# Performance work log

Measured on AMD Instinct MI355X. Metric: run time of the kernel, lower is better.

Reference implementation:

```python
import math
import jax
import jax.numpy as jnp
from jax import lax

D_MODEL = 1024
BATCH = 1
SEQ = 16384
DEPTH = 4
DEC_BATCH = 32
DEC_SEQ = 64

CHUNK = 64
EPS = 1e-6
N_BRANCH = 3
D_FF = 4 * D_MODEL

A_HEADS = 4
A_DK = 128
A_DV = 128
A_KW = A_HEADS * A_DK
A_VW = A_HEADS * A_DV
A_BLOCK = 32

B_WIDTH = 512
B_BLOCKS = 8
B_BW = B_WIDTH // B_BLOCKS
B_CONV = 4
RG_C = 8.0

C_HEADS = 4
C_DK = 128
C_DV = 128
C_KW = C_HEADS * C_DK
C_VW = C_HEADS * C_DV
C_QKV = 2 * C_KW + C_VW
C_CONV = 4
C_BLOCK = CHUNK

IN_SIZES = (A_KW, A_KW, A_VW, A_VW, B_WIDTH, B_WIDTH, C_QKV, C_VW, C_HEADS, C_HEADS, N_BRANCH * D_MODEL)
D_IN = 2 * A_KW + 2 * A_VW + 2 * B_WIDTH + C_QKV + C_VW + 2 * C_HEADS + N_BRANCH * D_MODEL


def split_points():
    pts, acc = [], 0
    for s in IN_SIZES[:-1]:
        acc += s
        pts.append(acc)
    return pts


def rms_norm(x, w):
    xf = x.astype(jnp.float32)
    y = xf * lax.rsqrt(jnp.mean(xf * xf, axis=-1, keepdims=True) + EPS)
    return (y * w.astype(jnp.float32)).astype(x.dtype)


def l2_norm(x):
    return x * lax.rsqrt(jnp.sum(x * x, axis=-1, keepdims=True) + EPS)


def causal_dwconv(x, prev, w):
    width = w.shape[0]
    t = x.shape[1]
    xp = jnp.concatenate([prev.astype(x.dtype), x], axis=1)
    y = xp[:, 0:t] * w[0]
    for j in range(1, width):
        y = y + xp[:, j:j + t] * w[j]
    return y, xp[:, t:]


def to_blocks(a, block):
    b, t = a.shape[:2]
    n = -(-t // block)
    a = jnp.pad(a, [(0, 0), (0, n * block - t)] + [(0, 0)] * (a.ndim - 2))
    a = a.reshape((b, n, block) + a.shape[2:])
    perm = (1, 0, 3, 2) + tuple(range(4, a.ndim))
    return a.transpose(perm)


def from_blocks(o, t):
    n, b, h, l, d = o.shape
    return o.transpose(1, 0, 3, 2, 4).reshape(b, n * l, h, d)[:, :t]


def hgrn2_core(q, k, v, logf, s0):
    t = q.shape[1]
    qb, kb, vb, gb = (to_blocks(a, A_BLOCK) for a in (q, k, v, logf))
    incl = jnp.tril(jnp.ones((A_BLOCK, A_BLOCK), dtype=bool))

    def step(s, inp):
        q_i, k_i, v_i, g_i = inp
        b = jnp.cumsum(g_i, axis=2)
        diff = b[:, :, :, None, :] - b[:, :, None, :, :]
        decay = jnp.exp(jnp.where(incl[:, :, None], diff, -jnp.inf))
        attn = jnp.einsum('bhtk,bhsk,bhtsk->bhts', q_i, k_i, decay)
        o = jnp.einsum('bhts,bhsv->bhtv', attn, v_i) + jnp.einsum('bhtk,bhkv->bhtv', q_i * jnp.exp(b), s)
        b_last = b[:, :, -1:, :]
        s = jnp.exp(b_last)[:, :, 0, :, None] * s + jnp.einsum('bhsk,bhsv->bhkv', k_i * jnp.exp(b_last - b), v_i)
        return s, o

    s, o = lax.scan(step, s0.astype(jnp.float32), (qb, kb, vb, gb))
    return from_blocks(o, t), s


def gdn_core(q, k, v, g, beta, s0):
    t = q.shape[1]
    qb, kb, vb = (to_blocks(a, C_BLOCK) for a in (q, k, v))
    gb, bb = to_blocks(g, C_BLOCK), to_blocks(beta, C_BLOCK)
    gc = jnp.cumsum(gb, axis=-1)
    incl = jnp.tril(jnp.ones((C_BLOCK, C_BLOCK), dtype=bool))
    strict = jnp.tril(jnp.ones((C_BLOCK, C_BLOCK), dtype=bool), -1)
    decay = jnp.exp(jnp.where(incl, gc[..., :, None] - gc[..., None, :], -jnp.inf))
    k_beta = kb * bb[..., None]
    a_mat = jnp.where(strict, jnp.einsum('nbhtk,nbhsk->nbhts', k_beta, kb) * decay, 0.0)
    eye = jnp.eye(C_BLOCK, dtype=jnp.float32)
    t_mat = lax.linalg.triangular_solve(eye + a_mat, jnp.broadcast_to(eye, a_mat.shape),
                                        left_side=True, lower=True, unit_diagonal=True)
    u = jnp.einsum('nbhts,nbhsv->nbhtv', t_mat, vb * bb[..., None])
    w = jnp.einsum('nbhts,nbhsk->nbhtk', t_mat, k_beta * jnp.exp(gc)[..., None])
    qk = jnp.where(incl, jnp.einsum('nbhtk,nbhsk->nbhts', qb, kb) * decay, 0.0)

    def step(s, inp):
        q_i, k_i, u_i, w_i, g_i, qk_i = inp
        v_new = u_i - jnp.einsum('bhtk,bhkv->bhtv', w_i, s)
        o = (jnp.einsum('bhtk,bhkv->bhtv', q_i * jnp.exp(g_i)[..., None], s)
             + jnp.einsum('bhts,bhsv->bhtv', qk_i, v_new))
        g_last = g_i[..., -1:]
        s = (s * jnp.exp(g_last)[..., None]
             + jnp.einsum('bhtk,bhtv->bhkv', k_i * jnp.exp(g_last - g_i)[..., None], v_new))
        return s, o

    s, o = lax.scan(step, s0.astype(jnp.float32), (qb, kb, u, w, gc, qk))
    return from_blocks(o, t), s


def rg_lru(x, h0, w_a, b_a, w_x, b_x, lam, first):
    f32 = jnp.float32
    b, t, _ = x.shape
    xf = x.astype(f32)
    xb = xf.reshape(b, t, B_BLOCKS, B_BW)
    r = jax.nn.sigmoid(jnp.einsum('btnc,ncd->btnd', xb, w_a.astype(f32)).reshape(b, t, B_WIDTH) + b_a.astype(f32))
    i = jax.nn.sigmoid(jnp.einsum('btnc,ncd->btnd', xb, w_x.astype(f32)).reshape(b, t, B_WIDTH) + b_x.astype(f32))
    log_a = -RG_C * r * jax.nn.softplus(-lam.astype(f32))
    a = jnp.exp(log_a)
    mult = jnp.sqrt(-jnp.expm1(2.0 * log_a))
    if first:
        mult = mult.at[:, 0].set(1.0)
    u = mult * i * xf
    u = u.at[:, 0].add(a[:, 0] * h0.astype(f32))

    def combine(e1, e2):
        return e1[0] * e2[0], e2[0] * e1[1] + e2[1]

    _, h = lax.associative_scan(combine, (a, u), axis=1)
    return h, h[:, -1]


def trunk_layer(x, states, p, lb, first):
    f32 = jnp.float32
    s_a, h_b, conv_b, s_c, conv_c = states
    bsz, t, _ = x.shape
    h = rms_norm(x, p['pre_mix'])
    z = h @ p['w_in']
    (za_q, za_f, za_i, za_g, zb_x, zb_g, zc_qkv, zc_g, zc_beta, zc_alpha, z_merge) = jnp.split(z, split_points(), axis=-1)

    qa = jax.nn.silu(za_q.astype(f32)).reshape(bsz, t, A_HEADS, A_DK)
    zf = za_f.astype(f32)
    lbf = lb.astype(f32)
    logf = jnp.logaddexp(jnp.log(lbf), jnp.log1p(-lbf) + jax.nn.log_sigmoid(zf))
    ka = (1.0 - lbf) * jax.nn.sigmoid(-zf)
    va = za_i.astype(f32).reshape(bsz, t, A_HEADS, A_DV)
    oa, s_a_new = hgrn2_core(qa, ka.reshape(bsz, t, A_HEADS, A_DK), va, logf.reshape(bsz, t, A_HEADS, A_DK), s_a)
    oa = rms_norm(oa, p['a_norm']) * jax.nn.silu(za_g.astype(f32)).reshape(bsz, t, A_HEADS, A_DV)
    oa = oa.reshape(bsz, t, A_VW).astype(x.dtype)

    xb_c, conv_b_new = causal_dwconv(zb_x, conv_b, p['b_conv_w'])
    xb_c = xb_c + p['b_conv_b']
    hb, h_b_new = rg_lru(xb_c, h_b, p['b_gate_a_w'], p['b_gate_a_b'], p['b_gate_x_w'], p['b_gate_x_b'], p['b_lambda'], first)
    ob = (jax.nn.gelu(zb_g.astype(f32)) * hb).astype(x.dtype)

    qkv, conv_c_new = causal_dwconv(zc_qkv, conv_c, p['c_conv_w'])
    qkv = jax.nn.silu(qkv.astype(f32))
    qc, kc, vc = jnp.split(qkv, [C_KW, 2 * C_KW], axis=-1)
    qc = l2_norm(qc.reshape(bsz, t, C_HEADS, C_DK)) * (C_DK ** -0.5)
    kc = l2_norm(kc.reshape(bsz, t, C_HEADS, C_DK))
    vc = vc.reshape(bsz, t, C_HEADS, C_DV)
    beta = jax.nn.sigmoid(zc_beta.astype(f32))
    gdec = -jnp.exp(p['c_a_log'].astype(f32)) * jax.nn.softplus(zc_alpha.astype(f32) + p['c_dt_bias'].astype(f32))
    oc, s_c_new = gdn_core(qc, kc, vc, gdec, beta, s_c)
    oc = rms_norm(oc, p['c_norm']) * jax.nn.silu(zc_g.astype(f32)).reshape(bsz, t, C_HEADS, C_DV)
    oc = oc.reshape(bsz, t, C_VW).astype(x.dtype)

    gates = jax.nn.sigmoid(z_merge.astype(f32)).reshape(bsz, t, N_BRANCH, D_MODEL).astype(x.dtype)
    merged = (gates[:, :, 0] * (oa @ p['w_br_a']) + gates[:, :, 1] * (ob @ p['w_br_b'])
              + gates[:, :, 2] * (oc @ p['w_br_c']))
    x = x + rms_norm(merged @ p['w_out'], p['post_mix'])

    h2 = rms_norm(x, p['pre_mlp'])
    m = jnp.square(jax.nn.relu(h2 @ p['w_up'])) @ p['w_down']
    x = x + rms_norm(m, p['post_mlp'])
    new = (s_a_new, h_b_new, conv_b_new, s_c_new, conv_c_new)
    return x, tuple(n.astype(o.dtype) for n, o in zip(new, states))


def setup_inputs(seed: int = 0) -> dict:
    key = jax.random.key(seed)
    ks = jax.random.split(key, 32)
    f32 = jnp.float32

    def nrm(k, shape, scale):
        return scale * jax.random.normal(k, shape, f32)

    def gain(k, shape):
        return 1.0 + 0.02 * jax.random.normal(k, shape, f32)

    u = jax.random.uniform(ks[20], (DEPTH, B_WIDTH), f32, 0.9, 0.999)
    a_base = u ** (1.0 / RG_C)
    b_lambda = jnp.log(a_base) - jnp.log1p(-a_base)
    c_a_log = jnp.log(jax.random.uniform(ks[22], (DEPTH, C_HEADS), f32, 1.0, 16.0))
    dt = jnp.exp(jax.random.uniform(ks[23], (DEPTH, C_HEADS), f32, math.log(1e-3), math.log(1e-1)))
    c_dt_bias = dt + jnp.log(-jnp.expm1(-dt))
    return {
        'x_prompt': nrm(ks[0], (BATCH, SEQ, D_MODEL), 1.0),
        'x_sample': nrm(ks[1], (DEC_BATCH, DEC_SEQ, D_MODEL), 1.0),
        'state_hgrn': nrm(ks[2], (DEPTH, DEC_BATCH, A_HEADS, A_DK, A_DV), 0.5),
        'state_rglru': nrm(ks[3], (DEPTH, DEC_BATCH, B_WIDTH), 0.5),
        'state_rglru_conv': nrm(ks[4], (DEPTH, DEC_BATCH, B_CONV - 1, B_WIDTH), 1.0),
        'state_gdn': nrm(ks[5], (DEPTH, DEC_BATCH, C_HEADS, C_DK, C_DV), 0.1),
        'state_gdn_conv': nrm(ks[6], (DEPTH, DEC_BATCH, C_CONV - 1, C_QKV), 1.0),
        'lb_raw': nrm(ks[7], (DEPTH, A_KW), 0.1),
        'norm_pre_mix': gain(ks[8], (DEPTH, D_MODEL)),
        'norm_post_mix': gain(ks[9], (DEPTH, D_MODEL)),
        'norm_pre_mlp': gain(ks[10], (DEPTH, D_MODEL)),
        'norm_post_mlp': gain(ks[11], (DEPTH, D_MODEL)),
        'w_in': nrm(ks[12], (DEPTH, D_MODEL, D_IN), D_MODEL ** -0.5),
        'a_norm': gain(ks[13], (DEPTH, A_DV)),
        'b_conv_w': nrm(ks[14], (DEPTH, B_CONV, B_WIDTH), 0.5),
        'b_conv_b': nrm(ks[15], (DEPTH, B_WIDTH), 0.01),
        'b_gate_a_w': nrm(ks[16], (DEPTH, B_BLOCKS, B_BW, B_BW), B_BW ** -0.5),
        'b_gate_a_b': nrm(ks[17], (DEPTH, B_WIDTH), 0.01),
        'b_gate_x_w': nrm(ks[18], (DEPTH, B_BLOCKS, B_BW, B_BW), B_BW ** -0.5),
        'b_gate_x_b': nrm(ks[19], (DEPTH, B_WIDTH), 0.01),
# ... rest of the reference not shown
```

## Files before the change

### kernel.hip

```cpp
#include <hip/hip_runtime.h>
#include <hip/hip_cooperative_groups.h>
#include <cstdio>
namespace cg = cooperative_groups;

#ifndef MULTI_LAUNCH
#define MULTI_LAUNCH 0
#endif

typedef unsigned short u16;
typedef __attribute__((ext_vector_type(8))) short bf16x8;
typedef __attribute__((ext_vector_type(4))) float f32x4;
typedef __attribute__((ext_vector_type(4))) unsigned int u32x4;

constexpr int D = 1024, NTOK = 18432, TP = 16384, NCHUNK = 288, DEPTH = 4, DFF = 4096;
constexpr int DIN = 8200, ZS = 8320;
constexpr int ZA_Q = 0, ZA_F = 512, ZA_I = 1024, ZA_G = 1536, ZB_X = 2048, ZB_G = 2560, ZC_Q = 3072, ZC_V = 4096,
              ZC_G = 4608, ZC_BETA = 5120, ZC_ALPHA = 5124, Z_MERGE = 5128;
constexpr float EPS = 1e-6f;

constexpr size_t O_YP = 0, O_YS = 16777216, O_PH = 18874368, O_PR = 19136512, O_PRC = 19138560, O_PG = 19144704,
                 O_PGC = 19406848, O_SH = 19425280, O_SR = 27813888, O_SRC = 27879424, O_SG = 28076032, O_SGC = 36464640;

constexpr size_t WS_Z = 0;
constexpr size_t WS_WB = WS_Z + (size_t)NTOK * ZS * 2;
// ... 49 lines not shown
  const u16* pb = b + r * ldb + q * 8;
#pragma unroll
  for (int k = 0; k < K; k += 32) {
    bf16x8 af = *(const bf16x8*)(pa + k);
    bf16x8 bf = *(const bf16x8*)(pb + k);
    acc = __builtin_amdgcn_mfma_f32_16x16x32_bf16(af, bf, acc, 0, 0, 0);
  }
  return acc;
}

constexpr int BM = 128, BK = 64, LDT = 72;
constexpr int SMEM_BYTES = 75776;

template <int NJ>
__device__ __forceinline__ void gemm_tile(u16* smem, const u16* __restrict__ A, int lda, const u16* __restrict__ Bt,
                                          int ldb, int K, int m0, int n0, f32x4 (&acc)[4][NJ]) {
  OPAQUE_TID(tid);
  const int lane = tid & 63, wid = tid >> 6, wr = wid >> 1, wc = wid & 1, fr = lane & 15, fq = lane >> 4;
#pragma unroll
  for (int i = 0; i < 4; i++)
#pragma unroll
    for (int j = 0; j < NJ; j++) acc[i][j] = (f32x4){0.f, 0.f, 0.f, 0.f};
  const int lrow = tid >> 3, lc8 = (tid & 7) * 8;
  const u16* ga = A + (size_t)(m0 + lrow) * lda + lc8;
  const u16* gb = Bt + (size_t)(n0 + lrow) * ldb + lc8;
  u32x4 ra[4], rb[NJ];
#pragma unroll
  for (int i = 0; i < 4; i++) {
    ra[i] = *(const u32x4*)(ga + (size_t)i * 32 * lda);
    if (i < NJ) rb[i] = *(const u32x4*)(gb + (size_t)i * 32 * ldb);
  }
#pragma unroll
  for (int i = 0; i < 4; i++) {
    *(u32x4*)(smem + (lrow + i * 32) * LDT + lc8) = ra[i];
    if (i < NJ) *(u32x4*)(smem + BM * LDT + (lrow + i * 32) * LDT + lc8) = rb[i];
  }
  __syncthreads();
  const int nk = K / BK;
  for (int kt = 0; kt < nk; kt++) {
    const int cur = kt & 1;
    const bool more = (kt + 1 < nk);
    if (more) {
      ga += BK; gb += BK;
#pragma unroll
      for (int i = 0; i < 4; i++) {
        ra[i] = *(const u32x4*)(ga + (size_t)i * 32 * lda);
        if (i < NJ) rb[i] = *(const u32x4*)(gb + (size_t)i * 32 * ldb);
      }
    }
    const u16* a = smem + cur * 2 * BM * LDT + (wr * 64 + fr) * LDT + fq * 8;
    const u16* b = smem + cur * 2 * BM * LDT + BM * LDT + (wc * 16 * NJ + fr) * LDT + fq * 8;
#pragma unroll
    for (int ks = 0; ks < 2; ks++) {
      bf16x8 af[4], bf[NJ];
#pragma unroll
      for (int i = 0; i < 4; i++) {
        af[i] = *(const bf16x8*)(a + i * 16 * LDT + ks * 32);
        if (i < NJ) bf[i] = *(const bf16x8*)(b + i * 16 * LDT + ks * 32);
      }
#pragma unroll
      for (int i = 0; i < 4; i++)
#pragma unroll
        for (int j = 0; j < NJ; j++) acc[i][j] = __builtin_amdgcn_mfma_f32_16x16x32_bf16(af[i], bf[j], acc[i][j], 0, 0, 0);
    }
    if (more) {
      u16* sa = smem + (cur ^ 1) * 2 * BM * LDT;
#pragma unroll
      for (int i = 0; i < 4; i++) {
        *(u32x4*)(sa + (lrow + i * 32) * LDT + lc8) = ra[i];
        if (i < NJ) *(u32x4*)(sa + BM * LDT + (lrow + i * 32) * LDT + lc8) = rb[i];
      }
    }
    __syncthreads();
  }
}

__device__ __forceinline__ void tile_coords(int tile, int NT, int& mt, int& nt) {
  const int band = tile / (8 * NT), within = tile % (8 * NT);
  mt = band * 8 + (within & 7);
  nt = within >> 3;
}

__device__ __forceinline__ void gemm_phase(u16* smem, const u16* A, int lda, const u16* Bt, int ldb, int N, int K, u16* C, int ldc, int EPI) {
  const int NT = N / 128, MT = NTOK / 128;
  OPAQUE_TID(tid);
  const int lane = tid & 63, wid = tid >> 6, wr = wid >> 1, wc = wid & 1, fr = lane & 15, fq = lane >> 4;
  for (int tile = blockIdx.x; tile < MT * NT; tile += gridDim.x) {
    int mt, nt;
    tile_coords(tile, NT, mt, nt);
    f32x4 acc[4][4];
    gemm_tile<4>(smem, A, lda, Bt, ldb, K, mt * 128, nt * 128, acc);
#pragma unroll
    for (int i = 0; i < 4; i++)
#pragma unroll
      for (int j = 0; j < 4; j++)
#pragma unroll
        for (int e = 0; e < 4; e++) {
          const int row = mt * 128 + wr * 64 + i * 16 + fq * 4 + e, col = nt * 128 + wc * 64 + j * 16 + fr;
          float v = acc[i][j][e];
          if (EPI == 1) { v = fmaxf(v, 0.f); v = v * v; }
          C[(size_t)row * ldc + col] = f2bf(v);
        }
  }
}

__device__ __forceinline__ void glds16(const void* gsrc, unsigned lds_dst) {
  unsigned keep;
  asm volatile("s_mov_b32 %0, m0\n\ts_mov_b32 m0, %2\n\ts_nop 0\n\tglobal_load_lds_dwordx4 %1, off\n\ts_mov_b32 m0, %0"
               : "=&s"(keep) : "v"(gsrc), "s"(lds_dst) : "memory");
}

constexpr int BMB = 288, LDB_ = 40, STG = (BMB + 128) * LDB_;
constexpr int STGG = (BMB + 128) * 32;
__device__ __forceinline__ void gemm_big_phase(u16* smem, const u16* __restrict__ A, int lda, const u16* __restrict__ Bt, int ldb,
                                               int N, int K, u16* C, int ldc, int EPI) {
  const int NT = N / 128, MT = NTOK / BMB;
  OPAQUE_TID(tid);
  const int lane = tid & 63, wid = tid >> 6, wr = wid >> 1, wc = wid & 1, fr = lane & 15, fq = lane >> 4;
  const int nmc = (NT + 7) >> 3;
  const bool xcd_order = (gridDim.x == 512);
  const int nwork = xcd_order ? 8 * nmc * 64 : MT * NT;
  for (int w = blockIdx.x; w < nwork; w += gridDim.x) {
    int mt, nt;
    if (xcd_order) {
      const int q = (w >> 9) * 8 + (w & 7), slot = (w >> 3) & 63;
      mt = (q & 7) * 8 + (slot & 7); nt = (q >> 3) * 8 + (slot >> 3);
      if (nt >= NT) continue;
    } else {
      tile_coords(w, NT, mt, nt);
    }
    const int m0 = mt * BMB, n0 = nt * 128;
    f32x4 acc[9][4];
#pragma unroll
    for (int i = 0; i < 9; i++)
#pragma unroll
      for (int j = 0; j < 4; j++) acc[i][j] = (f32x4){0.f, 0.f, 0.f, 0.f};
    const int gl_row = lane >> 2, gl_c = (lane & 3) ^ ((lane >> 4) & 3);
    const unsigned oA = ((unsigned)(m0 + gl_row) * (unsigned)lda + gl_c * 8) * 2u;
    const unsigned oB = ((unsigned)(n0 + gl_row) * (unsigned)ldb + gl_c * 8) * 2u;
    const char* Ab = (const char*)A; const char* Bb = (const char*)Bt;
    const int pc = fq ^ (fr >> 2);
    const int nk = K / 32;
    const int uw = __builtin_amdgcn_readfirstlane(wid);
    const unsigned lds0 = (unsigned)__builtin_amdgcn_readfirstlane((int)(unsigned)(size_t)smem);
#define GG_STAGE(st_, kt_) do { \
      _Pragma("unroll") \
      for (int k_ = 0; k_ < 5; k_++) { \
        const int a_ = uw + 4 * k_; \
        if (a_ < 18) glds16(Ab + (oA + (unsigned)((16 * a_) * lda + (kt_) * 32) * 2u), lds0 + (unsigned)(((st_) * STGG + a_ * 512) * 2)); \
      } \
      _Pragma("unroll") \
      for (int k_ = 0; k_ < 2; k_++) { \
        const int b_ = uw + 4 * k_; \
        glds16(Bb + (oB + (unsigned)((16 * b_) * ldb + (kt_) * 32) * 2u), lds0 + (unsigned)(((st_) * STGG + 9216 + b_ * 512) * 2)); \
      } \
    } while (0)
    GG_STAGE(0, 0);
    asm volatile("s_waitcnt vmcnt(0)" ::: "memory");
    __syncthreads();
    for (int kt = 0; kt < nk; kt++) {
      const int cur = kt & 1;
      if (kt + 1 < nk) GG_STAGE(cur ^ 1, kt + 1);
      const u16* a = smem + cur * STGG + (wr * 144 + fr) * 32 + pc * 8;
      const u16* b = smem + cur * STGG + 9216 + (wc * 64 + fr) * 32 + pc * 8;
      bf16x8 bf[4];
#pragma unroll
      for (int j = 0; j < 4; j++) bf[j] = *(const bf16x8*)(b + j * 512);
#pragma unroll
      for (int i = 0; i < 9; i++) {
        const bf16x8 af = *(const bf16x8*)(a + i * 512);
#pragma unroll
        for (int j = 0; j < 4; j++) acc[i][j] = __builtin_amdgcn_mfma_f32_16x16x32_bf16(af, bf[j], acc[i][j], 0, 0, 0);
      }
      __builtin_amdgcn_sched_barrier(0);
      asm volatile("s_waitcnt vmcnt(0)" ::: "memory");
      __syncthreads();
    }
    {
      u16* scr = smem + STGG + wid * 16 * 72;
#pragma unroll
      for (int i = 0; i < 9; i++) {
#pragma unroll
        for (int j = 0; j < 4; j++)
#pragma unroll
          for (int e = 0; e < 4; e++) {
            float v = acc[i][j][e];
            if (EPI == 1) { v = fmaxf(v, 0.f); v = v * v; }
            scr[(fq * 4 + e) * 72 + j * 16 + fr] = f2bf(v);
          }
#pragma unroll
        for (int h = 0; h < 2; h++) {
          const int rr = h * 8 + (lane >> 3), cc = (lane & 7) * 8;
          const u32x4 v = *(const u32x4*)(scr + rr * 72 + cc);
          *(u32x4*)(C + (size_t)(m0 + wr * 144 + i * 16 + rr) * ldc + n0 + wc * 64 + cc) = v;
        }
      }
    }
  }
}

__device__ __forceinline__ void merge_phase(u16* smem, const Params& p) {
  const u16* z = (const u16*)(p.ws + WS_Z);
  const u16* wb = (const u16*)(p.ws + WS_WB) + WB_BR;
  const u16* ru = (const u16*)(p.ws + WS_RU);
  u16* H = (u16*)(p.ws + WS_H);
  const int NT = 8, MT = NTOK / 128;
  OPAQUE_TID(tid);
  const int lane = tid & 63, wid = tid >> 6, wr = wid >> 1, wc = wid & 1, fr = lane & 15, fq = lane >> 4;
  const int lrow = tid >> 3, lc8 = (tid & 7) * 8;
  for (int tile = blockIdx.x; tile < MT * NT; tile += gridDim.x) {
    int mt, nt;
    tile_coords(tile, NT, mt, nt);
    const int m0 = mt * 128, n0 = nt * 128;
    f32x4 tot[4][4], acc[4][4];
#pragma unroll
    for (int i = 0; i < 4; i++)
#pragma unroll
      for (int j = 0; j < 4; j++) { tot[i][j] = (f32x4){0.f, 0.f, 0.f, 0.f}; acc[i][j] = tot[i][j]; }
    u32x4 ra[4], rb[4];
    unsigned gv[4][4][2];
#define MG_LOAD(it_) do { \
      const int sg_ = (it_) >> 3, kk_ = (it_) & 7; \
      const u16* A_ = (sg_ == 0) ? z + ZA_I : (sg_ == 1) ? ru : z + ZC_V; \
      const int lda_ = (sg_ == 1) ? 512 : ZS; \
      const u16* ga_ = A_ + (size_t)(m0 + lrow) * lda_ + kk_ * 64 + lc8; \
      const u16* gb_ = wb + (size_t)sg_ * 1024 * 512 + (size_t)(n0 + lrow) * 512 + kk_ * 64 + lc8; \
      _Pragma("unroll") \
      for (int i = 0; i < 4; i++) ra[i] = *(const u32x4*)(ga_ + (size_t)i * 32 * lda_); \
      _Pragma("unroll") \
      for (int i = 0; i < 4; i++) rb[i] = *(const u32x4*)(gb_ + (size_t)i * 32 * 512); \
    } while (0)
#define MG_STORE(st_) do { \
      u16* sa_ = smem + (st_) * 2 * BM * LDT; \
      _Pragma("unroll") \
      for (int i = 0; i < 4; i++) *(u32x4*)(sa_ + (lrow + i * 32) * LDT + lc8) = ra[i]; \
      _Pragma("unroll") \
      for (int i = 0; i < 4; i++) *(u32x4*)(sa_ + BM * LDT + (lrow + i * 32) * LDT + lc8) = rb[i]; \
    } while (0)
    MG_LOAD(0);
    MG_STORE(0);
    __syncthreads();
    for (int it = 0; it < 24; it++) {
      const int cur = it & 1, sg = it >> 3, kk = it & 7;
      if (kk == 0) {
#pragma unroll
        for (int i = 0; i < 4; i++)
#pragma unroll
          for (int j = 0; j < 4; j++) {
            const u16* gp = z + (size_t)(m0 + wr * 64 + i * 16 + fq * 4) * ZS + Z_MERGE + sg * 1024 + n0 + wc * 64 + j * 16 + fr;
            gv[i][j][0] = (unsigned)gp[0] | ((unsigned)gp[ZS] << 16);
            gv[i][j][1] = (unsigned)gp[2 * ZS] | ((unsigned)gp[3 * ZS] << 16);
          }
      }
      if (it + 1 < 24) MG_LOAD(it + 1);
      const u16* a = smem + cur * 2 * BM * LDT + (wr * 64 + fr) * LDT + fq * 8;
      const u16* b = smem + cur * 2 * BM * LDT + BM * LDT + (wc * 64 + fr) * LDT + fq * 8;
#pragma unroll
      for (int ks = 0; ks < 2; ks++) {
        bf16x8 af[4], bf[4];
#pragma unroll
        for (int i = 0; i < 4; i++) af[i] = *(const bf16x8*)(a + i * 16 * LDT + ks * 32);
#pragma unroll
        for (int j = 0; j < 4; j++) bf[j] = *(const bf16x8*)(b + j * 16 * LDT + ks * 32);
#pragma unroll
        for (int i = 0; i < 4; i++)
#pragma unroll
          for (int j = 0; j < 4; j++) acc[i][j] = __builtin_amdgcn_mfma_f32_16x16x32_bf16(af[i], bf[j], acc[i][j], 0, 0, 0);
      }
      if (it + 1 < 24) MG_STORE(cur ^ 1);
      if (kk == 7) {
#pragma unroll
        for (int i = 0; i < 4; i++)
#pragma unroll
          for (int j = 0; j < 4; j++) {
            tot[i][j][0] += sigm(bf2f((u16)(gv[i][j][0] & 0xffff))) * acc[i][j][0];
            tot[i][j][1] += sigm(bf2f((u16)(gv[i][j][0] >> 16))) * acc[i][j][1];
            tot[i][j][2] += sigm(bf2f((u16)(gv[i][j][1] & 0xffff))) * acc[i][j][2];
            tot[i][j][3] += sigm(bf2f((u16)(gv[i][j][1] >> 16))) * acc[i][j][3];
            acc[i][j] = (f32x4){0.f, 0.f, 0.f, 0.f};
          }
      }
      __syncthreads();
    }
#pragma unroll
    for (int i = 0; i < 4; i++)
#pragma unroll
      for (int j = 0; j < 4; j++)
#pragma unroll
        for (int e = 0; e < 4; e++) {
          const int row = m0 + wr * 64 + i * 16 + fq * 4 + e, col = n0 + wc * 64 + j * 16 + fr;
          H[(size_t)row * 1024 + col] = f2bf(tot[i][j][e]);
        }
  }
}

__device__ __forceinline__ void merge_big_phase(u16* smem, const Params& p) {
  const u16* z = (const u16*)(p.ws + WS_Z);
  const u16* wb = (const u16*)(p.ws + WS_WB) + WB_BR;
  const u16* ru = (const u16*)(p.ws + WS_RU);
  u16* H = (u16*)(p.ws + WS_H);
  const int NT = 8, MT = NTOK / BMB;
  OPAQUE_TID(tid);
  const int lane = tid & 63, wid = tid >> 6, wr = wid >> 1, wc = wid & 1, fr = lane & 15, fq = lane >> 4;
  const int lrow = tid >> 2, lc8 = (tid & 3) * 8;
  for (int tile = blockIdx.x; tile < MT * NT; tile += gridDim.x) {
    int mt, nt;
    tile_coords(tile, NT, mt, nt);
    const int m0 = mt * BMB, n0 = nt * 128;
    f32x4 acc[9][4];
#pragma unroll
    for (int i = 0; i < 9; i++)
#pragma unroll
      for (int j = 0; j < 4; j++) acc[i][j] = (f32x4){0.f, 0.f, 0.f, 0.f};
    u32x4 ra[5], rb[2];
#define MB_LOAD() do { \
      _Pragma("unroll") \
      for (int i = 0; i < 4; i++) ra[i] = *(const u32x4*)(ga + (size_t)i * 64 * lda); \
      if (tid < 128) ra[4] = *(const u32x4*)(ga + (size_t)256 * lda); \
      _Pragma("unroll") \
      for (int i = 0; i < 2; i++) rb[i] = *(const u32x4*)(gb + (size_t)i * 64 * 512); \
    } while (0)
#define MB_STORE(stg_) do { \
      u16* sa_ = smem + (stg_) * STG; \
      _Pragma("unroll") \
      for (int i = 0; i < 4; i++) *(u32x4*)(sa_ + (lrow + i * 64) * LDB_ + lc8) = ra[i]; \
      if (tid < 128) *(u32x4*)(sa_ + (lrow + 256) * LDB_ + lc8) = ra[4]; \
      _Pragma("unroll") \
      for (int i = 0; i < 2; i++) *(u32x4*)(sa_ + (BMB + lrow + i * 64) * LDB_ + lc8) = rb[i]; \
    } while (0)
#define MB_GSTRIP_LOAD(G_, i_) do { \
        int t_ = tid; asm volatile("" : "+v"(t_)); \
        const int ln_ = t_ & 63, wd_ = t_ >> 6; \
        _Pragma("unroll") \
        for (int h = 0; h < 2; h++) { \
          const int rr = h * 8 + (ln_ >> 3), cc = (ln_ & 7) * 8; \
          nv[h] = *(const u32x4*)(z + (size_t)(m0 + (wd_ >> 1) * 144 + (i_) * 16 + rr) * ZS + Z_MERGE + (G_) * 1024 + n0 + (wd_ & 1) * 64 + cc); \
        } \
      } while (0)
#define MB_GATE(G_, INV) do { \
      u32x4 nv[2]; \
      MB_GSTRIP_LOAD(G_, 0); \
      _Pragma("unroll") \
      for (int i = 0; i < 9; i++) { \
        int t_ = tid; asm volatile("" : "+v"(t_));     \
        const int ln_ = t_ & 63, wd_ = t_ >> 6, fr_ = ln_ & 15, fq_ = ln_ >> 4; \
        u16* scr_ = smem + 2 * STG + wd_ * 16 * 72; \
        _Pragma("unroll") \
        for (int h = 0; h < 2; h++) { \
          const int rr = h * 8 + (ln_ >> 3), cc = (ln_ & 7) * 8; \
          *(u32x4*)(scr_ + rr * 72 + cc) = nv[h]; \
        } \
        if (i + 1 < 9) MB_GSTRIP_LOAD(G_, i + 1);     \
        _Pragma("unroll") \
        for (int j = 0; j < 4; j++) \
        _Pragma("unroll") \
          for (int e = 0; e < 4; e++) { \
            const float x_ = 1.f + __expf(-bf2f(scr_[(fq_ * 4 + e) * 72 + j * 16 + fr_])); \
            acc[i][j][e] *= (INV) ? x_ : __frcp_rn(x_); \
          } \
      } \
    } while (0)
    int lda = ZS;
    const u16* ga = z + ZA_I + (size_t)(m0 + lrow) * ZS + lc8;
    const u16* gb = wb + (size_t)(n0 + lrow) * 512 + lc8;
    MB_LOAD();
    MB_STORE(0);
    __syncthreads();
#pragma unroll 1
    for (int it = 0; it < 48; it++) {
      const int cur = it & 1;
      const bool more = (it + 1 < 48);
      if (more) {
        if (((it + 1) & 15) == 0) {
          const int sg_ = (it + 1) >> 4;
          lda = (sg_ == 1) ? 512 : ZS;
          ga = ((sg_ == 1) ? ru : z + ZC_V) + (size_t)(m0 + lrow) * lda + lc8;
          gb = wb + (size_t)sg_ * 1024 * 512 + (size_t)(n0 + lrow) * 512 + lc8;
        } else {
          ga += 32; gb += 32;
        }
        MB_LOAD();
      }
      const u16* a = smem + cur * STG + (wr * 144 + fr) * LDB_ + fq * 8;
      const u16* b = smem + cur * STG + (BMB + wc * 64 + fr) * LDB_ + fq * 8;
      bf16x8 bf[4];
#pragma unroll
      for (int j = 0; j < 4; j++) bf[j] = *(const bf16x8*)(b + j * 16 * LDB_);
#pragma unroll
      for (int i = 0; i < 9; i++) {
        const bf16x8 af = *(const bf16x8*)(a + i * 16 * LDB_);
#pragma unroll
        for (int j = 0; j < 4; j++) acc[i][j] = __builtin_amdgcn_mfma_f32_16x16x32_bf16(af, bf[j], acc[i][j], 0, 0, 0);
      }
      if (more) MB_STORE(cur ^ 1);
      if ((it & 15) == 15) {
        const int sg = it >> 4, napply = (sg < 2) ? 2 : 1;
#pragma unroll 1
        for (int q = 0; q < napply; q++) { MB_GATE(sg + q, q); }
      }
      __syncthreads();
    }
    {
#pragma unroll
      for (int i = 0; i < 9; i++) {
        int t_ = tid; asm volatile("" : "+v"(t_));
        const int ln_ = t_ & 63, wd_ = t_ >> 6, fr_ = ln_ & 15, fq_ = ln_ >> 4;
        u16* scr_ = smem + 2 * STG + wd_ * 16 * 72;
#pragma unroll
        for (int j = 0; j < 4; j++)
#pragma unroll
          for (int e = 0; e < 4; e++) scr_[(fq_ * 4 + e) * 72 + j * 16 + fr_] = f2bf(acc[i][j][e]);
#pragma unroll
        for (int h = 0; h < 2; h++) {
          const int rr = h * 8 + (ln_ >> 3), cc = (ln_ & 7) * 8;
          const u32x4 v = *(const u32x4*)(scr_ + rr * 72 + cc);
          *(u32x4*)(H + (size_t)(m0 + (wd_ >> 1) * 144 + i * 16 + rr) * 1024 + n0 + (wd_ & 1) * 64 + cc) = v;
        }
      }
    }
  }
}

__device__ __forceinline__ void conv_w_tile(float* sm, const float* __restrict__ W, int K, int N, u16* Wt, int kt, int nt) {
  OPAQUE_TID(tid);
  const int lane = tid & 63, wid = tid >> 6;
  const int n = nt * 64 + lane;
#pragma unroll
  for (int i = 0; i < 16; i++) {
    const int k = wid * 16 + i;
    sm[lane * 65 + k] = (n < N) ? W[(size_t)(kt * 64 + k) * N + n] : 0.f;
  }
  __syncthreads();
  const int nn = tid >> 2, ks = (tid & 3) * 16;
  const float* s = sm + nn * 65 + ks;
  uint4 o0, o1;
  o0.x = pack2(s[0], s[1]); o0.y = pack2(s[2], s[3]); o0.z = pack2(s[4], s[5]); o0.w = pack2(s[6], s[7]);
  o1.x = pack2(s[8], s[9]); o1.y = pack2(s[10], s[11]); o1.z = pack2(s[12], s[13]); o1.w = pack2(s[14], s[15]);
  u16* dst = Wt + (size_t)(nt * 64 + nn) * K + kt * 64 + ks;
  *(uint4*)dst = o0;
  *(uint4*)(dst + 8) = o1;
  __syncthreads();
}

__device__ __forceinline__ void wconv_phase(u16* smem, const Params& p, int l) {
  float* sm = (float*)smem;
  u16* wb = (u16*)(p.ws + WS_WB);
  const int total = 2080 + 384 + 256 + 1024 + 1024;
  for (int t = blockIdx.x; t < total; t += gridDim.x) {
    const float* src; u16* dst; int K, N, kt, nt;
    if (t < 2080) {
      src = opq(p.w_in) + (size_t)l * 1024 * DIN; K = 1024; N = DIN; dst = wb + WB_IN; kt = t / 130; nt = t % 130;
    } else if (t < 2080 + 384) {
      const int u = t - 2080, br = u / 128, v = u % 128;
      src = (br == 0 ? opq(p.w_br_a) : br == 1 ? opq(p.w_br_b) : opq(p.w_br_c)) + (size_t)l * 512 * 1024;
      K = 512; N = 1024; dst = wb + WB_BR + (size_t)br * 1024 * 512; kt = v / 16; nt = v % 16;
    } else if (t < 2080 + 384 + 256) {
      const int u = t - 2464;
      src = opq(p.w_out) + (size_t)l * 1024 * 1024; K = 1024; N = 1024; dst = wb + WB_OUT; kt = u / 16; nt = u % 16;
    } else if (t < 2080 + 384 + 256 + 1024) {
      const int u = t - 2720;
      src = opq(p.w_up) + (size_t)l * 1024 * 4096; K = 1024; N = 4096; dst = wb + WB_UP; kt = u / 64; nt = u % 64;
    } else {
      const int u = t - 3744;
      src = opq(p.w_down) + (size_t)l * 4096 * 1024; K = 4096; N = 1024; dst = wb + WB_DN; kt = u / 16; nt = u % 16;
    }
    conv_w_tile(sm, src, K, N, dst, kt, nt);
  }
}

__device__ __forceinline__ float wave_sum(float v) {
#pragma unroll
  for (int o = 32; o >= 1; o >>= 1) v += __shfl_xor(v, o);
  return v;
}

__device__ __forceinline__ void rowpass_phase(const Params& p, bool from_input, const u16* Y, const float* postw, const float* prew, u16* H) {
  OPAQUE_TID(tid);
  const int lane = tid & 63, wid = tid >> 6;
  const float* xpr = opq(p.x_prompt); const float* xsa = opq(p.x_sample); const float* xo = opq((const float*)p.out);
  const int stride = gridDim.x * 4;
  for (int row0 = blockIdx.x * 4 + wid; row0 < NTOK; row0 += 3 * stride) {
    float xv[3][16], yv[3][16];
#pragma unroll
    for (int k = 0; k < 3; k++) {
      const int row = min(row0 + k * stride, NTOK - 1);
      const float* xin = from_input ? (row < TP ? xpr + (size_t)row * D : xsa + (size_t)(row - TP) * D) : xo + (size_t)row * D;
#pragma unroll
      for (int i = 0; i < 4; i++) {
        const float4 v = *(const float4*)(xin + lane * 4 + i * 256);
        xv[k][i * 4] = v.x; xv[k][i * 4 + 1] = v.y; xv[k][i * 4 + 2] = v.z; xv[k][i * 4 + 3] = v.w;
      }
      if (Y) {
#pragma unroll
        for (int i = 0; i < 4; i++) {
          const uint2 v = *(const uint2*)(Y + (size_t)row * D + lane * 4 + i * 256);
          yv[k][i * 4] = bf2f((u16)(v.x & 0xffff)); yv[k][i * 4 + 1] = bf2f((u16)(v.x >> 16));
          yv[k][i * 4 + 2] = bf2f((u16)(v.y & 0xffff)); yv[k][i * 4 + 3] = bf2f((u16)(v.y >> 16));
        }
      }
    }
#pragma unroll
    for (int k = 0; k < 3; k++) {
      const int row = row0 + k * stride;
      if (row < NTOK) {
        if (Y) {
          float ss = 0.f;
#pragma unroll
          for (int i = 0; i < 16; i++) ss += yv[k][i] * yv[k][i];
          ss = wave_sum(ss);
          const float r = rsqrtf(ss * (1.f / D) + EPS);
#pragma unroll
          for (int i = 0; i < 4; i++) {
            const float4 w = *(const float4*)(postw + lane * 4 + i * 256);
            xv[k][i * 4] += yv[k][i * 4] * r * w.x; xv[k][i * 4 + 1] += yv[k][i * 4 + 1] * r * w.y;
            xv[k][i * 4 + 2] += yv[k][i * 4 + 2] * r * w.z; xv[k][i * 4 + 3] += yv[k][i * 4 + 3] * r * w.w;
          }
        }
        if (Y || from_input) {
#pragma unroll
          for (int i = 0; i < 4; i++)
            *(float4*)(p.out + (size_t)row * D + lane * 4 + i * 256) =
                make_float4(xv[k][i * 4], xv[k][i * 4 + 1], xv[k][i * 4 + 2], xv[k][i * 4 + 3]);
        }
        if (prew) {
          float ss = 0.f;
#pragma unroll
          for (int i = 0; i < 16; i++) ss += xv[k][i] * xv[k][i];
          ss = wave_sum(ss);
          const float r = rsqrtf(ss * (1.f / D) + EPS);
#pragma unroll
          for (int i = 0; i < 4; i++) {
            const float4 w = *(const float4*)(prew + lane * 4 + i * 256);
            uint2 o;
            o.x = pack2(xv[k][i * 4] * r * w.x, xv[k][i * 4 + 1] * r * w.y);
            o.y = pack2(xv[k][i * 4 + 2] * r * w.z, xv[k][i * 4 + 3] * r * w.w);
            *(uint2*)(H + (size_t)row * D + lane * 4 + i * 256) = o;
          }
        }
      }
    }
  }
}

__device__ __forceinline__ void hgrn_prep(u16* smem, const Params& p, int l, int c, int hd) {
  u16* z = (u16*)(p.ws + WS_Z);
  u16* sq = smem;
  u16* skt = smem + 64 * 136;
  u16* skh = smem + 2 * 64 * 136;
  float* sd = (float*)(smem + 3 * 64 * 136);
  OPAQUE_TID(tid);
  const int lane = tid & 63, wid = tid >> 6, fr = lane & 15, fq = lane >> 4;
  const int tok0 = c * 64;
  {
    const int hb = tid >> 7, ch = tid & 127, col = hd * 128 + ch;
    float lbv = 0.f;
    if (l > 0) {
      const float r0 = p.lb_raw[col], r1 = p.lb_raw[512 + col], r2 = p.lb_raw[1024 + col], r3 = p.lb_raw[1536 + col];
      const float m = fmaxf(fmaxf(r0, r1), fmaxf(r2, r3));
      const float e0 = __expf(r0 - m), e1 = __expf(r1 - m), e2 = __expf(r2 - m), e3 = __expf(r3 - m);
      const float inv = 1.f / (e0 + e1 + e2 + e3);
      lbv = e1 * inv;
      if (l > 1) lbv += e2 * inv;
      if (l > 2) lbv += e3 * inv;
    }
    {
      u32x4 rq[4], rf[4];
#pragma unroll
      for (int i = 0; i < 4; i++) {
        const int idx = tid + i * 256, row = idx >> 4, c8 = (idx & 15) * 8;
        rq[i] = *(const u32x4*)(z + (size_t)(tok0 + row) * ZS + ZA_Q + hd * 128 + c8);
        rf[i] = *(const u32x4*)(z + (size_t)(tok0 + row) * ZS + ZA_F + hd * 128 + c8);
      }
#pragma unroll
      for (int i = 0; i < 4; i++) {
        const int idx = tid + i * 256, row = idx >> 4, c8 = (idx & 15) * 8;
        *(u32x4*)(sq + row * 136 + c8) = rq[i];
        *(u32x4*)(skt + row * 136 + c8) = rf[i];
      }
    }
    __syncthreads();
    float bb[32];
    float run = 0.f;
#pragma unroll
    for (int t = 0; t < 32; t++) {
      const float zf = bf2f(skt[(hb * 32 + t) * 136 + ch]);
      const float f = lbv + (1.f - lbv) * sigm(zf);
      const float logf = (lbv > 0.f) ? __logf(f) : (fminf(zf, 0.f) - __logf(1.f + __expf(-fabsf(zf))));
      run += logf;
      bb[t] = run;
    }
    const float blast = run;
#pragma unroll
    for (int t = 0; t < 32; t++) {
      const int o = (hb * 32 + t) * 136 + ch;
      const float zq = bf2f(sq[o]), zf = bf2f(skt[o]);
      const float qv = silu(zq), kv = (1.f - lbv) * sigm(-zf);
      sq[o] = f2bf(qv * __expf(bb[t]));
      skt[o] = f2bf(kv * __expf(fminf(-bb[t], 80.f)));
      skh[o] = f2bf(kv * __expf(blast - bb[t]));
    }
    sd[hb * 128 + ch] = __expf(blast);
  }
  __syncthreads();
  {
    u16* qk = (u16*)(p.ws + WS_HQK);
    const int ti = wid;
    for (int si = 0; si < 4; si++) {
      f32x4 acc = (f32x4){0.f, 0.f, 0.f, 0.f};
      const bool upper = (ti < 2 && si >= 2);
      const bool cross = (ti >= 2 && si < 2);
      if (!upper && !((ti >> 1) == (si >> 1) && si > ti))
        acc = mma_lds_<128>(lane, sq + ti * 16 * 136, 136, (cross ? skh : skt) + si * 16 * 136, 136, acc);
#pragma unroll
      for (int e = 0; e < 4; e++) {
        const int t = ti * 16 + fq * 4 + e, s = si * 16 + fr;
        float v = acc[e];
        if (!cross && s > t) v = 0.f;
        qk[(size_t)(tok0 + t) * 256 + hd * 64 + s] = f2bf(v);
      }
    }
  }
  {
#pragma unroll 4
    for (int i = 0; i < 32; i++) {
      const int e = tid + i * 256, t = e >> 7, ch = e & 127;
      float v = bf2f(sq[t * 136 + ch]);
      if (t >= 32) v *= sd[ch];
      z[(size_t)(tok0 + t) * ZS + ZA_Q + hd * 128 + ch] = f2bf(v);
    }
    u16* kpt = (u16*)(p.ws + WS_HKPT) + (size_t)(c * 4 + hd) * 128 * 64;
#pragma unroll 4
    for (int i = 0; i < 32; i++) {
      const int e = tid + i * 256, dk = e >> 6, t = e & 63;
      float v = bf2f(skh[t * 136 + dk]);
      if (t < 32) v *= sd[128 + dk];
      kpt[dk * 64 + t] = f2bf(v);
    }
    if (tid < 128) ((float*)(p.ws + WS_HDA))[c * 512 + hd * 128 + tid] = sd[tid] * sd[128 + tid];
  }
  __syncthreads();
}

__device__ __forceinline__ void gdn_prep(u16* smem, const Params& p, int l, int c, int hd) {
  const u16* z = (const u16*)(p.ws + WS_Z);
  u16* sq = smem;
  u16* sk = smem + 64 * 136;
  u16* sv = smem + 2 * 64 * 136;
  float* sAm = (float*)(smem + 3 * 64 * 136);
  float* sgc = sAm + 64 * 68;
  float* sbeta = sgc + 64;
  OPAQUE_TID(tid);
  const int lane = tid & 63, wid = tid >> 6, fr = lane & 15, fq = lane >> 4;
  const int tok0 = c * 64;
  const bool first = (c == 0) || (c >= 256);
  const int sb = c - 256;
  u16* sraw = (u16*)sAm;
  u32x4 rraw[3][5];
#pragma unroll
  for (int part = 0; part < 3; part++)
#pragma unroll
    for (int i = 0; i < 5; i++) {
      const int idx = tid + i * 256, row = idx >> 4, c8 = (idx & 15) * 8, rr = row - 3;
      const int colq = part * 512 + hd * 128 + c8;
      u32x4 v = (u32x4){0u, 0u, 0u, 0u};
      if (idx < 67 * 16) {
        if (rr >= 0 || !first) {
          v = *(const u32x4*)(z + (size_t)(tok0 + rr) * ZS + ZC_Q + colq);
        } else if (c >= 256) {
          const float* st = p.st_gdn_conv + ((size_t)(l * 32 + sb) * 3 + row) * 1536 + colq;
          const float4 f0 = *(const float4*)st, f1 = *(const float4*)(st + 4);
          v = (u32x4){pack2(f0.x, f0.y), pack2(f0.z, f0.w), pack2(f1.x, f1.y), pack2(f1.z, f1.w)};
        }
      }
      rraw[part][i] = v;
    }
#pragma unroll
  for (int part = 0; part < 3; part++) {
    if (part > 0) __syncthreads();
#pragma unroll
    for (int i = 0; i < 5; i++) {
      const int idx = tid + i * 256, row = idx >> 4, c8 = (idx & 15) * 8;
      if (idx < 67 * 16) *(u32x4*)(sraw + row * 136 + c8) = rraw[part][i];
    }
    __syncthreads();
    {
      const int cc = tid & 127, half = tid >> 7, colq = part * 512 + hd * 128 + cc;
      const float* cw = p.c_conv_w + (size_t)l * 4 * 1536 + colq;
      const float w0 = cw[0], w1 = cw[1536], w2 = cw[2 * 1536], w3 = cw[3 * 1536];
      const u16* src = sraw + (half * 32) * 136 + cc;
      u16* dst = smem + part * 64 * 136 + (half * 32) * 136 + cc;
      float x0 = bf2f(src[0]), x1 = bf2f(src[136]), x2 = bf2f(src[2 * 136]);
#pragma unroll 8
      for (int t = 0; t < 32; t++) {
        const float x3 = bf2f(src[(t + 3) * 136]);
        const float y = w0 * x0 + w1 * x1 + w2 * x2 + w3 * x3;
        dst[t * 136] = f2bf(silu(y));
        x0 = x1; x1 = x2; x2 = x3;
      }
      if ((c == 255 || c >= 256) && half == 0) {
        float* dsto = (c == 255) ? p.out + O_PGC + (size_t)l * 3 * 1536 : p.out + O_SGC + (size_t)(l * 32 + sb) * 3 * 1536;
#pragma unroll
        for (int j = 0; j < 3; j++) dsto[j * 1536 + colq] = bf2f(sraw[(64 + j) * 136 + cc]);
      }
    }
  }
  __syncthreads();
  {
    const int t = tid >> 2, qd = tid & 3;
#pragma unroll
    for (int part = 0; part < 2; part++) {
// ... 802 lines not shown
```

Before: 6.706 ms.

## Use direct global-to-LDS loads with swizzled layout in merge GEMM phase

Replaces the register-staged global loads and LDS stores in the merge GEMM with direct global-to-LDS 16-byte loads (glds16) into a packed, XOR-swizzled 32-wide stage layout, with explicit vmcnt waits before the barrier. This is meant to free the VGPRs that held the staged tiles and drop the separate LDS store instructions. The swizzled column index is meant to avoid bank conflicts without padding. It relies on the helpers glds16 and STGG defined elsewhere, and on the read and write swizzles matching.

New measurement: 6.653 ms. No clear change (-0.8%).

```diff
diff --git a/kernel.hip b/kernel.hip
--- a/kernel.hip
+++ b/kernel.hip
@@ -375,7 +375,6 @@
   const int NT = 8, MT = NTOK / BMB;
   OPAQUE_TID(tid);
   const int lane = tid & 63, wid = tid >> 6, wr = wid >> 1, wc = wid & 1, fr = lane & 15, fq = lane >> 4;
-  const int lrow = tid >> 2, lc8 = (tid & 3) * 8;
   for (int tile = blockIdx.x; tile < MT * NT; tile += gridDim.x) {
     int mt, nt;
     tile_coords(tile, NT, mt, nt);
@@ -385,21 +384,27 @@
     for (int i = 0; i < 9; i++)
 #pragma unroll
       for (int j = 0; j < 4; j++) acc[i][j] = (f32x4){0.f, 0.f, 0.f, 0.f};
-    u32x4 ra[5], rb[2];
-#define MB_LOAD() do { \
+    const int gl_row = lane >> 2, gl_c = (lane & 3) ^ ((lane >> 4) & 3);
+    const int pc = fq ^ (fr >> 2);
+    const int uw = __builtin_amdgcn_readfirstlane(wid);
+    const unsigned lds0 = (unsigned)__builtin_amdgcn_readfirstlane((int)(unsigned)(size_t)smem);
+#define MB_STAGE(st_, it_) do { \
+      const int sg_ = (it_) >> 4, kk_ = (it_) & 15; \
+      const char* A_ = (const char*)((sg_ == 0) ? z + ZA_I : (sg_ == 1) ? ru : z + ZC_V); \
+      const int lda_ = (sg_ == 1) ? 512 : ZS; \
+      const char* B_ = (const char*)(wb + (size_t)sg_ * 1024 * 512); \
+      const unsigned oA_ = ((unsigned)(m0 + gl_row) * (unsigned)lda_ + gl_c * 8 + kk_ * 32) * 2u; \
+      const unsigned oB_ = ((unsigned)(n0 + gl_row) * 512u + gl_c * 8 + kk_ * 32) * 2u; \
       _Pragma("unroll") \
-      for (int i = 0; i < 4; i++) ra[i] = *(const u32x4*)(ga + (size_t)i * 64 * lda); \
-      if (tid < 128) ra[4] = *(const u32x4*)(ga + (size_t)256 * lda); \
+      for (int k_ = 0; k_ < 5; k_++) { \
+        const int a_ = uw + 4 * k_; \
+        if (a_ < 18) glds16(A_ + (oA_ + (unsigned)(16 * a_ * lda_) * 2u), lds0 + (unsigned)(((st_) * STGG + a_ * 512) * 2)); \
+      } \
       _Pragma("unroll") \
-      for (int i = 0; i < 2; i++) rb[i] = *(const u32x4*)(gb + (size_t)i * 64 * 512); \
-    } while (0)
-#define MB_STORE(stg_) do { \
-      u16* sa_ = smem + (stg_) * STG; \
-      _Pragma("unroll") \
-      for (int i = 0; i < 4; i++) *(u32x4*)(sa_ + (lrow + i * 64) * LDB_ + lc8) = ra[i]; \
-      if (tid < 128) *(u32x4*)(sa_ + (lrow + 256) * LDB_ + lc8) = ra[4]; \
-      _Pragma("unroll") \
-      for (int i = 0; i < 2; i++) *(u32x4*)(sa_ + (BMB + lrow + i * 64) * LDB_ + lc8) = rb[i]; \
+      for (int k_ = 0; k_ < 2; k_++) { \
+        const int b_ = uw + 4 * k_; \
+        glds16(B_ + (oB_ + (unsigned)(16 * b_ * 512) * 2u), lds0 + (unsigned)(((st_) * STGG + 9216 + b_ * 512) * 2)); \
+      } \
     } while (0)
 #define MB_GSTRIP_LOAD(G_, i_) do { \
         int t_ = tid; asm volatile("" : "+v"(t_)); \
@@ -417,7 +422,7 @@
       for (int i = 0; i < 9; i++) { \
         int t_ = tid; asm volatile("" : "+v"(t_));     \
         const int ln_ = t_ & 63, wd_ = t_ >> 6, fr_ = ln_ & 15, fq_ = ln_ >> 4; \
-        u16* scr_ = smem + 2 * STG + wd_ * 16 * 72; \
+        u16* scr_ = smem + 2 * STGG + wd_ * 16 * 72; \
         _Pragma("unroll") \
         for (int h = 0; h < 2; h++) { \
           const int rr = h * 8 + (ln_ >> 3), cc = (ln_ & 7) * 8; \
@@ -433,44 +438,31 @@
           } \
       } \
     } while (0)
-    int lda = ZS;
-    const u16* ga = z + ZA_I + (size_t)(m0 + lrow) * ZS + lc8;
-    const u16* gb = wb + (size_t)(n0 + lrow) * 512 + lc8;
-    MB_LOAD();
-    MB_STORE(0);
+    MB_STAGE(0, 0);
+    asm volatile("s_waitcnt vmcnt(0)" ::: "memory");
     __syncthreads();
 #pragma unroll 1
     for (int it = 0; it < 48; it++) {
       const int cur = it & 1;
-      const bool more = (it + 1 < 48);
-      if (more) {
-        if (((it + 1) & 15) == 0) {
-          const int sg_ = (it + 1) >> 4;
-          lda = (sg_ == 1) ? 512 : ZS;
-          ga = ((sg_ == 1) ? ru : z + ZC_V) + (size_t)(m0 + lrow) * lda + lc8;
-          gb = wb + (size_t)sg_ * 1024 * 512 + (size_t)(n0 + lrow) * 512 + lc8;
-        } else {
-          ga += 32; gb += 32;
-        }
-        MB_LOAD();
-      }
-      const u16* a = smem + cur * STG + (wr * 144 + fr) * LDB_ + fq * 8;
-      const u16* b = smem + cur * STG + (BMB + wc * 64 + fr) * LDB_ + fq * 8;
+      if (it + 1 < 48) MB_STAGE(cur ^ 1, it + 1);
+      const u16* a = smem + cur * STGG + (wr * 144 + fr) * 32 + pc * 8;
+      const u16* b = smem + cur * STGG + 9216 + (wc * 64 + fr) * 32 + pc * 8;
       bf16x8 bf[4];
 #pragma unroll
-      for (int j = 0; j < 4; j++) bf[j] = *(const bf16x8*)(b + j * 16 * LDB_);
+      for (int j = 0; j < 4; j++) bf[j] = *(const bf16x8*)(b + j * 512);
 #pragma unroll
       for (int i = 0; i < 9; i++) {
-        const bf16x8 af = *(const bf16x8*)(a + i * 16 * LDB_);
+        const bf16x8 af = *(const bf16x8*)(a + i * 512);
 #pragma unroll
         for (int j = 0; j < 4; j++) acc[i][j] = __builtin_amdgcn_mfma_f32_16x16x32_bf16(af, bf[j], acc[i][j], 0, 0, 0);
       }
-      if (more) MB_STORE(cur ^ 1);
+      __builtin_amdgcn_sched_barrier(0);
       if ((it & 15) == 15) {
         const int sg = it >> 4, napply = (sg < 2) ? 2 : 1;
 #pragma unroll 1
         for (int q = 0; q < napply; q++) { MB_GATE(sg + q, q); }
       }
+      asm volatile("s_waitcnt vmcnt(0)" ::: "memory");
       __syncthreads();
     }
     {
@@ -478,7 +470,7 @@
       for (int i = 0; i < 9; i++) {
         int t_ = tid; asm volatile("" : "+v"(t_));
         const int ln_ = t_ & 63, wd_ = t_ >> 6, fr_ = ln_ & 15, fq_ = ln_ >> 4;
-        u16* scr_ = smem + 2 * STG + wd_ * 16 * 72;
+        u16* scr_ = smem + 2 * STGG + wd_ * 16 * 72;
 #pragma unroll
         for (int j = 0; j < 4; j++)
 #pragma unroll
```
